# Kernel tuning notes

Measured on AMD Instinct MI355X. Metric: run time of the kernel, lower is better.

## Reference

```python
import math
import jax, jax.numpy as jnp
from jax import lax

D_MODEL = 2048
BATCH = 1
SEQ = 16384
DEPTH = 4

HEAD_DIM = 128
N_HEADS_A = D_MODEL // HEAD_DIM
N_HEADS_B = D_MODEL // HEAD_DIM
N_KV_GROUPS = 4
HEADS_PER_GROUP = N_HEADS_B // N_KV_GROUPS
D_FF = 4 * D_MODEL
N_A_LAYERS = DEPTH // 2
N_B_LAYERS = DEPTH - N_A_LAYERS
Q_BLOCK = 128
CMP_BLOCK = 32
CMP_STRIDE = 16
CMP_HIDDEN = 256
SEL_BLOCK = 64
N_SELECTED = 16
SEL_RATIO = SEL_BLOCK // CMP_STRIDE
WINDOW = 512
N_BUCKETS = 32
REL_MAX_DIST = 2048
ALPHA = (2.0 * DEPTH) ** 0.25
BETA = (8.0 * DEPTH) ** -0.25
LN_EPS = 1e-5
FORCED_SCORE = 1e4
NEG_BIG = -1e30


def layer_norm(x, g, b):
    xf = x.astype(jnp.float32)
    mu = jnp.mean(xf, axis=-1, keepdims=True)
    var = jnp.mean(jnp.square(xf - mu), axis=-1, keepdims=True)
    y = (xf - mu) * lax.rsqrt(var + LN_EPS)
    return (y * g + b).astype(x.dtype)


def masked_softmax(logits, mask):
    logits = jnp.where(mask, logits, NEG_BIG)
    m = jnp.max(logits, axis=-1, keepdims=True)
    e = jnp.where(mask, jnp.exp(logits - m), 0.0)
    return e / jnp.maximum(jnp.sum(e, axis=-1, keepdims=True), 1e-30)


def rel_bucket(dist):
    n = jnp.maximum(dist, 0)
    exact = N_BUCKETS // 2
    nf = jnp.maximum(n, 1).astype(jnp.float32)
    large = exact + (jnp.log(nf / exact) / math.log(REL_MAX_DIST / exact) * (N_BUCKETS - exact)).astype(jnp.int32)
    large = jnp.minimum(large, N_BUCKETS - 1)
    return jnp.where(n < exact, n, large)


def sq_relu_mlp(x, w1, w2):
    return jnp.square(jax.nn.relu(x @ w1)) @ w2


def fox_attention(x, w_in, b_f, w_o):
    B, S, _ = x.shape
    H, dh = N_HEADS_A, HEAD_DIM
    proj = x @ w_in
    q = proj[..., :H * dh].reshape(B, S, H, dh).transpose(0, 2, 1, 3) * (dh ** -0.5)
    k = proj[..., H * dh:2 * H * dh].reshape(B, S, H, dh).transpose(0, 2, 1, 3)
    v = proj[..., 2 * H * dh:3 * H * dh].reshape(B, S, H, dh).transpose(0, 2, 1, 3)
    log_f = jax.nn.log_sigmoid((proj[..., 3 * H * dh:] + b_f).astype(jnp.float32))
    cum = jnp.cumsum(log_f, axis=1).transpose(0, 2, 1)
    key_pos = jnp.arange(S)

    def block(i):
        t0 = i * Q_BLOCK
        t = t0 + jnp.arange(Q_BLOCK)
        qb = lax.dynamic_slice_in_dim(q, t0, Q_BLOCK, axis=2)
        cb = lax.dynamic_slice_in_dim(cum, t0, Q_BLOCK, axis=2)
        logits = jnp.einsum('bhqd,bhkd->bhqk', qb, k).astype(jnp.float32) + (cb[..., :, None] - cum[..., None, :])
        p = masked_softmax(logits, key_pos[None, :] <= t[:, None])
        o = jnp.einsum('bhqk,bhkd->bqhd', p.astype(v.dtype), v)
        return o.reshape(B, Q_BLOCK, H * dh)

    out = lax.map(block, jnp.arange(S // Q_BLOCK))
    out = out.transpose(1, 0, 2, 3).reshape(B, S, H * dh)
    return out @ w_o


def compress_blocks(kv_raw, pos, w1, w2):
    B, G, S, dh = kv_raw.shape
    chunks = kv_raw.reshape(B, G, S // CMP_STRIDE, CMP_STRIDE, dh)
    blocks = jnp.concatenate([chunks[:, :, :-1], chunks[:, :, 1:]], axis=3) + pos
    flat = blocks.reshape(B, G, blocks.shape[2], CMP_BLOCK * dh)
    return jax.nn.gelu(flat @ w1) @ w2


def shared_kv(h, kv_w, cmp_pos_k, cmp_pos_v, cmp_k_w1, cmp_k_w2, cmp_v_w1, cmp_v_w2):
    B, S, _ = h.shape
    kv = (h @ kv_w).reshape(B, S, 6, N_KV_GROUPS, HEAD_DIM).transpose(2, 0, 3, 1, 4)
    k_cmp = compress_blocks(kv[0], cmp_pos_k, cmp_k_w1, cmp_k_w2)
    v_cmp = compress_blocks(kv[1], cmp_pos_v, cmp_v_w1, cmp_v_w2)
    return k_cmp, v_cmp, kv[2], kv[3], kv[4], kv[5]


def nsa_attention(x, w_in, w_o, rel_bias, k_cmp, v_cmp, k_sel, v_sel, k_win, v_win):
    B, S, _ = x.shape
    H, G, R, dh = N_HEADS_B, N_KV_GROUPS, HEADS_PER_GROUP, HEAD_DIM
    proj = x @ w_in
    q = proj[..., :H * dh].reshape(B, S, G, R, dh).transpose(0, 2, 3, 1, 4) * (dh ** -0.5)
    gates = jax.nn.sigmoid(proj[..., H * dh:].astype(jnp.float32)).reshape(B, S, H, 3).astype(x.dtype)
    n_cmp = k_cmp.shape[2]
    n_sel_blocks = S // SEL_BLOCK
    n_top = min(N_SELECTED, n_sel_blocks)
    table = rel_bias.T.reshape(G, R, N_BUCKETS)
    cmp_end = jnp.arange(n_cmp) * CMP_STRIDE + CMP_BLOCK - 1
    k_win_p = jnp.pad(k_win, ((0, 0), (0, 0), (WINDOW, 0), (0, 0)))
    v_win_p = jnp.pad(v_win, ((0, 0), (0, 0), (WINDOW, 0), (0, 0)))
    b_idx = jnp.arange(B)[:, None, None, None]
    g_idx = jnp.arange(G)[:, None, None, None][None]
    g_idx = g_idx.reshape(1, G, 1, 1)
    gi = jnp.arange(G).reshape(1, G, 1, 1, 1)
    ri = jnp.arange(R).reshape(1, 1, R, 1, 1)
    j_blk = jnp.arange(n_sel_blocks)

    def block(i):
        t0 = i * Q_BLOCK
        t = t0 + jnp.arange(Q_BLOCK)
        qb = lax.dynamic_slice_in_dim(q, t0, Q_BLOCK, axis=3)
        d_c = t[:, None] - cmp_end[None, :]
        lg = jnp.einsum('bgrqd,bgnd->bgrqn', qb, k_cmp).astype(jnp.float32) + table[:, :, rel_bucket(d_c)]
        p_cmp = masked_softmax(lg, d_c >= 0)
        o_cmp = jnp.einsum('bgrqn,bgnd->bgrqd', p_cmp.astype(v_cmp.dtype), v_cmp)
        imp = jnp.pad(jnp.sum(p_cmp, axis=2), ((0, 0), (0, 0), (0, 0), (1, 1)))
        imp_sel = imp[..., :-1].reshape(B, G, Q_BLOCK, n_sel_blocks, SEL_RATIO).sum(-1) + imp[..., SEL_RATIO::SEL_RATIO]
        blk_t = t // SEL_BLOCK
        forced = (j_blk[None, :] == 0) | (j_blk[None, :] == blk_t[:, None]) | (j_blk[None, :] == blk_t[:, None] - 1)
        valid = j_blk[None, :] <= blk_t[:, None]
        score = jnp.where(forced, FORCED_SCORE, jnp.where(valid, imp_sel, -1.0))
        _, top = lax.top_k(score, n_top)
        tok = (top[..., None] * SEL_BLOCK + jnp.arange(SEL_BLOCK)).reshape(B, G, Q_BLOCK, n_top * SEL_BLOCK)
        ks = k_sel[b_idx, g_idx, tok]
        vs = v_sel[b_idx, g_idx, tok]
        d_s = t[:, None] - tok
        lg = jnp.einsum('bgrqd,bgqld->bgrql', qb, ks).astype(jnp.float32) + table[gi, ri, rel_bucket(d_s)[:, :, None]]
        p = masked_softmax(lg, (d_s >= 0)[:, :, None])
        o_sel = jnp.einsum('bgrql,bgqld->bgrqd', p.astype(vs.dtype), vs)
        kw = lax.dynamic_slice_in_dim(k_win_p, t0, WINDOW + Q_BLOCK, axis=2)
        vw = lax.dynamic_slice_in_dim(v_win_p, t0, WINDOW + Q_BLOCK, axis=2)
        s = t0 - WINDOW + jnp.arange(WINDOW + Q_BLOCK)
        d_w = t[:, None] - s[None, :]
        mask_w = (s[None, :] >= 0) & (d_w >= 0) & (d_w < WINDOW)
        lg = jnp.einsum('bgrqd,bgkd->bgrqk', qb, kw).astype(jnp.float32) + table[:, :, rel_bucket(d_w)]
        p = masked_softmax(lg, mask_w)
        o_win = jnp.einsum('bgrqk,bgkd->bgrqd', p.astype(vw.dtype), vw)
        to_bqhd = lambda o: o.transpose(0, 3, 1, 2, 4).reshape(B, Q_BLOCK, H, dh)
        g = lax.dynamic_slice_in_dim(gates, t0, Q_BLOCK, axis=1)
        out = g[..., 0:1] * to_bqhd(o_cmp) + g[..., 1:2] * to_bqhd(o_sel) + g[..., 2:3] * to_bqhd(o_win)
        return out.reshape(B, Q_BLOCK, H * dh)

    out = lax.map(block, jnp.arange(S // Q_BLOCK))
    out = out.transpose(1, 0, 2, 3).reshape(B, S, H * dh)
    return out @ w_o


def setup_inputs(seed: int = 0) -> dict:
    key = jax.random.key(seed)
    ks = jax.random.split(key, 24)
    D, dh, G = D_MODEL, HEAD_DIM, N_KV_GROUPS
    nrm = lambda k, shape, scale: jax.random.normal(k, shape, jnp.float32) * scale
    x = nrm(ks[0], (BATCH, SEQ, D), 1.0)
    fox_w_in = jnp.concatenate([
        nrm(ks[1], (N_A_LAYERS, D, 2 * N_HEADS_A * dh), D ** -0.5),
        nrm(ks[2], (N_A_LAYERS, D, N_HEADS_A * dh), BETA * D ** -0.5),
        nrm(ks[3], (N_A_LAYERS, D, N_HEADS_A), D ** -0.5),
    ], axis=-1)
    fox_b_f = 2.0 + nrm(ks[4], (N_A_LAYERS, N_HEADS_A), 1.0)
    fox_w_o = nrm(ks[5], (N_A_LAYERS, D, D), BETA * D ** -0.5)
    nsa_w_in = nrm(ks[6], (N_B_LAYERS, D, N_HEADS_B * dh + 3 * N_HEADS_B), D ** -0.5)
    nsa_w_o = nrm(ks[7], (N_B_LAYERS, D, D), BETA * D ** -0.5)
    slot_scale = jnp.array([1.0, BETA, 1.0, BETA, 1.0, BETA], jnp.float32)[None, :, None]
    kv_w = (nrm(ks[8], (D, 6, G * dh), D ** -0.5) * slot_scale).reshape(D, 6 * G * dh)
    cmp_pos_k = nrm(ks[9], (CMP_BLOCK, dh), 0.1)
    cmp_pos_v = nrm(ks[10], (CMP_BLOCK, dh), 0.1)
    cmp_k_w1 = nrm(ks[11], (CMP_BLOCK * dh, CMP_HIDDEN), (CMP_BLOCK * dh) ** -0.5)
    cmp_k_w2 = nrm(ks[12], (CMP_HIDDEN, dh), CMP_HIDDEN ** -0.5)
    cmp_v_w1 = nrm(ks[13], (CMP_BLOCK * dh, CMP_HIDDEN), (CMP_BLOCK * dh) ** -0.5)
    cmp_v_w2 = nrm(ks[14], (CMP_HIDDEN, dh), CMP_HIDDEN ** -0.5)
    rel_bias = nrm(ks[15], (N_BUCKETS, N_HEADS_B), 0.5)
    mlp_w1 = nrm(ks[16], (DEPTH, D, D_FF), D ** -0.5)
    mlp_w2 = nrm(ks[17], (DEPTH, D_FF, D), BETA * D_FF ** -0.5)
    ln1_g = 1.0 + nrm(ks[18], (DEPTH, D), 0.02)
    ln1_b = nrm(ks[19], (DEPTH, D), 0.02)
    ln2_g = 1.0 + nrm(ks[20], (DEPTH, D), 0.02)
    ln2_b = nrm(ks[21], (DEPTH, D), 0.02)
    return {"x": x, "fox_w_in": fox_w_in, "fox_b_f": fox_b_f, "fox_w_o": fox_w_o,
            "nsa_w_in": nsa_w_in, "nsa_w_o": nsa_w_o, "kv_w": kv_w,
            "cmp_pos_k": cmp_pos_k, "cmp_pos_v": cmp_pos_v,
            "cmp_k_w1": cmp_k_w1, "cmp_k_w2": cmp_k_w2, "cmp_v_w1": cmp_v_w1, "cmp_v_w2": cmp_v_w2,
            "rel_bias": rel_bias, "mlp_w1": mlp_w1, "mlp_w2": mlp_w2,
            "ln1_g": ln1_g, "ln1_b": ln1_b, "ln2_g": ln2_g, "ln2_b": ln2_b}


def reference(x, fox_w_in, fox_b_f, fox_w_o, nsa_w_in, nsa_w_o, kv_w,
              cmp_pos_k, cmp_pos_v, cmp_k_w1, cmp_k_w2, cmp_v_w1, cmp_v_w2,
              rel_bias, mlp_w1, mlp_w2, ln1_g, ln1_b, ln2_g, ln2_b):
    h = x
    kv = None
    for layer in range(DEPTH):
        if layer < N_A_LAYERS:
            mix = fox_attention(h, fox_w_in[layer], fox_b_f[layer], fox_w_o[layer])
        else:
            b = layer - N_A_LAYERS
            mix = nsa_attention(h, nsa_w_in[b], nsa_w_o[b], rel_bias, *kv)
        h = layer_norm(ALPHA * h + mix, ln1_g[layer], ln1_b[layer])
        h = layer_norm(ALPHA * h + sq_relu_mlp(h, mlp_w1[layer], mlp_w2[layer]), ln2_g[layer], ln2_b[layer])
        if layer == N_A_LAYERS - 1:
            kv = shared_kv(h, kv_w, cmp_pos_k, cmp_pos_v, cmp_k_w1, cmp_k_w2, cmp_v_w1, cmp_v_w2)
    return h
```

## Files before the change

kernel.hip:

```cpp
#include <hip/hip_runtime.h>
#include <hip/hip_cooperative_groups.h>
#include <hip/hip_fp16.h>
#include <cstdio>
#include <cstdint>
namespace cg = cooperative_groups;
namespace pg8 {
#define PG8_LAS __attribute__((address_space(3)))
typedef unsigned short bf16_t;
typedef short bf16x8 __attribute__((ext_vector_type(8)));
typedef float f32x4 __attribute__((ext_vector_type(4)));
typedef unsigned u32x4 __attribute__((ext_vector_type(4)));
constexpr int BM = 256, BK = 64, HALF = 128, HTB = HALF * BK * 2  , STAGE_BYTES = 8 * HTB, NXCD = 8, WGM = 8;

__host__ __device__ __forceinline__ int lds_byte(int r, int c) { const int st = (r >> 4) * 2 + (c >> 5), rr = r & 15, cc = c & 31, ob = rr * 64 + cc * 2; return st * 1024 + (ob ^ (((ob >> 9) & 1) << 5)); }
__host__ __device__ __forceinline__ void stage_rc(int b, int& R, int& C) { const int st = b / 1024, sb = b % 1024, swz = sb ^ (((sb >> 9) & 1) << 5); R = (st >> 1) * 16 + swz / 64; C = (st & 1) * 32 + (swz % 64) / 2; }
__host__ __device__ __forceinline__ int perm32(int rho) { const int n = rho >> 4, i = rho & 15; return 8 * (i >> 2) + 4 * n + (i & 3); }

struct Unit { int pm, pn; };
struct Gemm { const bf16_t* A; const bf16_t* Bt; int M, N, K, lda, ldb; };

struct StaticOrder {
    int nM, nN, nwg, G, c;
    __host__ __device__ void init(int M, int N, int G_, int c_) { nM = M / BM; nN = N / BM; nwg = nM * nN; G = G_; c = c_; }
    __host__ __device__ bool next(int i, Unit& u) const {
// ... 235 lines not shown
                    *(f32x4*)(out + off + bj * 128) = r0 * ALPHA_ + acc[ai][bj][m][0]; *(f32x4*)(out + off + bj * 128 + 4) = r1 * ALPHA_ + acc[ai][bj][m][1]; } }
    }
};
struct EpiRelu2 {
    static constexpr bool PERM = true, AFTER_DRAIN = false;
    bf16_t* O;
    __device__ __forceinline__ void operator()(const f32x4 (&acc)[2][2][4][2], const Unit& u, int wr, int wc, int fr, int fq) const {
        const int row0 = u.pm * 256 + wr * 64 + fr; const int c0 = u.pn * 256 + wc * 32 + 8 * fq;
#pragma unroll
        for (int ai = 0; ai < 2; ++ai)
#pragma unroll
            for (int m = 0; m < 4; ++m) { bf16_t* rowp = O + (size_t)(row0 + ai * 128 + m * 16) * FF + c0;
#pragma unroll
                for (int bj = 0; bj < 2; ++bj) { f32x4 a = acc[ai][bj][m][0], b = acc[ai][bj][m][1];
#pragma unroll
                    for (int e = 0; e < 4; ++e) { a[e] = fmaxf(a[e], 0.f); a[e] *= a[e]; b[e] = fmaxf(b[e], 0.f); b[e] *= b[e]; }
                    *(u32x4*)(rowp + bj * 128) = pack8bf(a, b); } }
    }
};
__device__ __forceinline__ int vt_pos(int ko) { return ((ko & 15) >> 2) * 8 + ((ko >> 4) << 2) + (ko & 3); }
struct EpiKV {
    static constexpr bool PERM = true, AFTER_DRAIN = false;
    bf16_t* kv; bf16_t* rawk; bf16_t* rawv; bf16_t* vt; bf16_t* kf;
    __device__ __forceinline__ void operator()(const f32x4 (&acc)[2][2][4][2], const Unit& u, int wr, int wc, int fr, int fq) const {
        const int row0 = u.pm * 256 + wr * 64 + fr;
#pragma unroll
        for (int bj = 0; bj < 2; ++bj) {
            const int cg_ = u.pn * 256 + bj * 128; const int slot = cg_ >> 9, g = (cg_ & 511) >> 7; const int d0 = wc * 32 + 8 * fq;
#pragma unroll
            for (int ai = 0; ai < 2; ++ai)
#pragma unroll
                for (int m = 0; m < 4; ++m) { const int row = row0 + ai * 128 + m * 16; const f32x4 a = acc[ai][bj][m][0], b = acc[ai][bj][m][1];
                    if (slot < 2) { bf16_t* dst = (slot == 0 ? rawk : rawv) + ((size_t)g * S_ + row) * 128 + d0; *(u32x4*)dst = pack8bf(a, b); }
                    else if (slot == 2) { const int blk = row >> 6, kin = row & 63;
                        *(u32x4*)(kf + ((size_t)((g * 256 + blk) * 16 + (kin >> 4) * 4 + wc)) * 512 + (fq * 16 + (kin & 15)) * 8) = pack8bf(a, b); }
                    else if (slot == 3) { const u32x4 w = pack8bf(a, b); const int blk = row >> 6, kin = row & 63, pos = vt_pos(kin & 31);
                        bf16_t* dst = vt + ((size_t)((g * 256 + blk) * 16 + (wc * 2 + (fq >> 1)) * 2 + (kin >> 5))) * 512 + ((pos >> 3) * 16 + (fq & 1) * 8) * 8 + (pos & 7);
                        dst[0] = (bf16_t)(w.x & 0xffffu); dst[8] = (bf16_t)(w.x >> 16); dst[16] = (bf16_t)(w.y & 0xffffu); dst[24] = (bf16_t)(w.y >> 16);
                        dst[32] = (bf16_t)(w.z & 0xffffu); dst[40] = (bf16_t)(w.z >> 16); dst[48] = (bf16_t)(w.w & 0xffffu); dst[56] = (bf16_t)(w.w >> 16); }
                    else { *(u32x4*)(kv + (size_t)row * NKV + cg_ + d0) = pack8bf(a, b); } }
        }
    }
};
struct EpiPart {
    static constexpr bool PERM = true, AFTER_DRAIN = false;
    float* P;
    __device__ __forceinline__ void operator()(const f32x4 (&acc)[2][2][4][2], const Unit& u, int wr, int wc, int fr, int fq) const {
        const int row0 = u.pm * 256 + wr * 64 + fr; const int c0 = wc * 32 + 8 * fq;
#pragma unroll
        for (int ai = 0; ai < 2; ++ai)
#pragma unroll
            for (int m = 0; m < 4; ++m) { float* rowp = P + (size_t)(row0 + ai * 128 + m * 16) * 256 + c0;
#pragma unroll
                for (int bj = 0; bj < 2; ++bj) { *(f32x4*)(rowp + bj * 128) = acc[ai][bj][m][0]; *(f32x4*)(rowp + bj * 128 + 4) = acc[ai][bj][m][1]; } }
    }
};

__device__ __forceinline__ unsigned f2bf(float f) { unsigned u = __builtin_bit_cast(unsigned, f); return (u + 0x7fffu + ((u >> 16) & 1u)) >> 16; }
__device__ __forceinline__ unsigned pk2(float lo, float hi) { return f2bf(lo) | (f2bf(hi) << 16); }
__device__ __forceinline__ float wave_sum(float v) {
#pragma unroll
    for (int o = 1; o < 64; o <<= 1) v += __shfl_xor(v, o);
    return v;
}
template <int CTRL> __device__ __forceinline__ float dppf(float v) { return __uint_as_float((unsigned)__builtin_amdgcn_update_dpp(0, (int)__float_as_uint(v), CTRL, 0xF, 0xF, true)); }
__device__ __forceinline__ float wave_max_fast(float v) {
    v = fmaxf(v, dppf<0xB1>(v)); v = fmaxf(v, dppf<0x4E>(v)); v = fmaxf(v, dppf<0x141>(v)); v = fmaxf(v, dppf<0x140>(v));
    const float a = __uint_as_float((unsigned)__builtin_amdgcn_readlane((int)__float_as_uint(v), 0)), b = __uint_as_float((unsigned)__builtin_amdgcn_readlane((int)__float_as_uint(v), 16));
    const float c = __uint_as_float((unsigned)__builtin_amdgcn_readlane((int)__float_as_uint(v), 32)), d = __uint_as_float((unsigned)__builtin_amdgcn_readlane((int)__float_as_uint(v), 48));
    return fmaxf(fmaxf(a, b), fmaxf(c, d));
}
__device__ __forceinline__ float wave_sum_fast(float v) {
    v += dppf<0xB1>(v); v += dppf<0x4E>(v); v += dppf<0x141>(v); v += dppf<0x140>(v);
    const float a = __uint_as_float((unsigned)__builtin_amdgcn_readlane((int)__float_as_uint(v), 0)), b = __uint_as_float((unsigned)__builtin_amdgcn_readlane((int)__float_as_uint(v), 16));
    const float c = __uint_as_float((unsigned)__builtin_amdgcn_readlane((int)__float_as_uint(v), 32)), d = __uint_as_float((unsigned)__builtin_amdgcn_readlane((int)__float_as_uint(v), 48));
    return (a + b) + (c + d);
}
__device__ __forceinline__ float wave_max(float v) {
#pragma unroll
    for (int o = 1; o < 64; o <<= 1) v = fmaxf(v, __shfl_xor(v, o));
    return v;
}
__device__ __forceinline__ void transpose_item(const float* W, int K, int ld, int ncols, bf16_t* WT, LAS float* scr, int item, int lane) {
    const int nblk = ncols / 32, kb = item / nblk, nb = item % nblk, k0 = 64 * kb, n0 = 32 * nb;
#pragma unroll 8
    for (int i = 0; i < 32; ++i) { const int kk = 2 * i + (lane >> 5); scr[kk * 33 + (lane & 31)] = W[(size_t)(k0 + kk) * ld + n0 + (lane & 31)]; }
    asm volatile("s_waitcnt lgkmcnt(0)" ::: "memory");
    const int c = lane & 7;
#pragma unroll
    for (int j = 0; j < 4; ++j) { const int n = (lane >> 3) + 8 * j; const LAS float* s = scr + (8 * c) * 33 + n;
        u32x4 o; o.x = pk2(s[0 * 33], s[1 * 33]); o.y = pk2(s[2 * 33], s[3 * 33]); o.z = pk2(s[4 * 33], s[5 * 33]); o.w = pk2(s[6 * 33], s[7 * 33]);
        *(u32x4*)(WT + (size_t)(n0 + n) * K + k0 + 8 * c) = o; }
    asm volatile("s_waitcnt lgkmcnt(0)" ::: "memory");
}
__device__ __forceinline__ int rel_bucket_dev(int n) {
    if (n < 16) return n;
    int lg = 16 + (int)(__logf((float)n / 16.0f) / 4.852030263919617f * 16.0f);
    return lg > 31 ? 31 : lg;
}

struct Params { const float* in[20]; float* out; unsigned char* ws; };
typedef const Params __attribute__((address_space(4)))* KP;
#define KARGS() ({ KP q_ = (KP)__builtin_amdgcn_kernarg_segment_ptr(); asm volatile("" : "+s"(q_)); q_; })
enum { I_X = 0, I_FOXWIN, I_FOXBF, I_FOXWO, I_NSAWIN, I_NSAWO, I_KVW, I_POSK, I_POSV, I_CK1, I_CK2, I_CV1, I_CV2, I_RELB, I_W1, I_W2, I_LN1G, I_LN1B, I_LN2G, I_LN2B };

__device__ __forceinline__ void prologue(KP p, LAS unsigned char* lds) {
    int tid_ = threadIdx.x; asm volatile("" : "+v"(tid_));
    const int tid = tid_, lane = tid & 63, wave = tid >> 6;
    const int gw = blockIdx.x * 8 + wave, NGW = gridDim.x * 8;
    LAS float* scr = (LAS float*)(lds + wave * 16384);
    unsigned char* ws = p->ws;
    long base = 0;
#define TR(src, K, ld, ncols, dst) do { const long n_ = (long)((K) / 64) * ((ncols) / 32); \
        for (long it = gw; it < n_; it += NGW) transpose_item((src), (K), (ld), (ncols), (dst), scr, (int)it, lane); } while (0)
    for (int L = 0; L < 2; ++L) {
        TR(p->in[I_FOXWIN] + (size_t)L * DM * 6160, DM, 6160, 6144, (bf16_t*)(ws + WS_WFOXIN) + (size_t)L * NFOX * DM);
        TR(p->in[I_FOXWO] + (size_t)L * DM * DM, DM, DM, DM, (bf16_t*)(ws + WS_WFOXO) + (size_t)L * DM * DM);
        TR(p->in[I_NSAWIN] + (size_t)L * DM * 2096, DM, 2096, 2048, (bf16_t*)(ws + WS_WNSAIN) + (size_t)L * NNSA * DM);
        TR(p->in[I_NSAWO] + (size_t)L * DM * DM, DM, DM, DM, (bf16_t*)(ws + WS_WNSAO) + (size_t)L * DM * DM);
    }
    TR(p->in[I_KVW], DM, NKV, NKV, (bf16_t*)(ws + WS_WKV));
    for (int L = 0; L < 4; ++L) {
        TR(p->in[I_W1] + (size_t)L * DM * FF, DM, FF, FF, (bf16_t*)(ws + WS_W1) + (size_t)L * FF * DM);
        TR(p->in[I_W2] + (size_t)L * FF * DM, FF, DM, DM, (bf16_t*)(ws + WS_W2) + (size_t)L * DM * FF);
    }
    TR(p->in[I_CK1], 4096, 256, 256, (bf16_t*)(ws + WS_WC1));
    TR(p->in[I_CV1], 4096, 256, 256, (bf16_t*)(ws + WS_WC1) + (size_t)256 * 4096);
#undef TR
    (void)base;
    const int gt = blockIdx.x * 512 + tid, NGT = gridDim.x * 512;
    for (int i = gt; i < 2 * 256 * DM; i += NGT) { const int L = i / (256 * DM), r = (i / DM) % 256, k = i % DM;
        const float v = r < 16 ? p->in[I_FOXWIN][(size_t)L * DM * 6160 + (size_t)k * 6160 + 6144 + r] : 0.f;
        ((bf16_t*)(ws + WS_WFOXIN))[(size_t)L * NFOX * DM + (size_t)(6144 + r) * DM + k] = (bf16_t)f2bf(v); }
    for (int i = gt; i < 2 * 256 * DM; i += NGT) { const int L = i / (256 * DM), r = (i / DM) % 256, k = i % DM;
        const float v = r < 48 ? p->in[I_NSAWIN][(size_t)L * DM * 2096 + (size_t)k * 2096 + 2048 + r] : 0.f;
        ((bf16_t*)(ws + WS_WNSAIN))[(size_t)L * NNSA * DM + (size_t)(2048 + r) * DM + k] = (bf16_t)f2bf(v); }
    { const f32x4* x4 = (const f32x4*)p->in[I_X]; u32x2* o = (u32x2*)(ws + WS_HBF);
      for (int i = gt; i < S_ * DM / 4; i += NGT) { const f32x4 v = x4[i]; u32x2 w; w.x = pk2(v[0], v[1]); w.y = pk2(v[2], v[3]); o[i] = w; } }
    { float* lut = (float*)(ws + WS_LUT);
      for (int i = gt; i < 16 * 2048; i += NGT) { const int h = i >> 11, d = i & 2047; lut[i] = p->in[I_RELB][rel_bucket_dev(d) * 16 + h]; } }
    { float* part = (float*)(ws + WS_CBP);
      for (int i = gt; i < 2 * 64 * 256; i += NGT) { const int mat = i / (64 * 256), ch = (i / 256) % 64, c = i % 256;
          const float* pos = p->in[mat ? I_POSV : I_POSK]; const float* w1 = p->in[mat ? I_CV1 : I_CK1]; float s = 0.f;
          for (int j = ch * 64; j < ch * 64 + 64; ++j) s += pos[j] * w1[(size_t)j * 256 + c];
          part[i] = s; } }
    if (gt < 64) ((unsigned*)(ws + WS_NRM))[gt] = 0u;
    { bf16_t* rk = (bf16_t*)(ws + WS_RAWK) + (size_t)4 * S_ * 128; bf16_t* rv = (bf16_t*)(ws + WS_RAWV) + (size_t)4 * S_ * 128;
      for (int i = gt; i < 32 * 128; i += NGT) { rk[i] = 0; rv[i] = 0; } }
}

__device__ __forceinline__ void ln_phase(const float* pre, const float* gam, const float* bet, float* h32, bf16_t* hbf) {
    int tid_ = threadIdx.x; asm volatile("" : "+v"(tid_));
    const int tid = tid_, lane = tid & 63, wave = tid >> 6;
    const int gw = blockIdx.x * 8 + wave, NGW = gridDim.x * 8;
    f32x4 nx[8];
    if (gw < S_) { const f32x4* xr = (const f32x4*)(pre + (size_t)gw * DM) + lane;
#pragma unroll
        for (int j = 0; j < 8; ++j) nx[j] = xr[64 * j]; }
#pragma nounroll
    for (int row = gw; row < S_; row += NGW) {
        f32x4 v[8]; float s = 0.f;
#pragma unroll
        for (int j = 0; j < 8; ++j) { v[j] = nx[j]; s += (v[j][0] + v[j][1]) + (v[j][2] + v[j][3]); }
        if (row + NGW < S_) { const f32x4* xr = (const f32x4*)(pre + (size_t)(row + NGW) * DM) + lane;
#pragma unroll
            for (int j = 0; j < 8; ++j) nx[j] = xr[64 * j]; }
        const float mean = wave_sum_fast(s) * (1.f / DM); float s2 = 0.f;
#pragma unroll
        for (int j = 0; j < 8; ++j) { v[j] = v[j] - mean; s2 += (v[j][0] * v[j][0] + v[j][1] * v[j][1]) + (v[j][2] * v[j][2] + v[j][3] * v[j][3]); }
        const float rstd = 1.f / sqrtf(wave_sum_fast(s2) * (1.f / DM) + LN_EPS_);
        f32x4* o4 = (f32x4*)(h32 + (size_t)row * DM) + lane; u32x2* o2 = (u32x2*)(hbf + (size_t)row * DM) + lane;
#pragma unroll
        for (int j = 0; j < 8; ++j) { const f32x4 g4 = ((const f32x4*)gam)[lane + 64 * j], b4 = ((const f32x4*)bet)[lane + 64 * j];
            const f32x4 y = v[j] * rstd * g4 + b4; o4[64 * j] = y; u32x2 w; w.x = pk2(y[0], y[1]); w.y = pk2(y[2], y[3]); o2[64 * j] = w; }
    }
}

__device__ __forceinline__ void scan_phase(KP p, LAS unsigned char* lds, bool do_cbias, int layer) {
    int tid_ = threadIdx.x; asm volatile("" : "+v"(tid_));
    const int tid = tid_; unsigned char* ws = p->ws;
    if (blockIdx.x < 16) {
        const int h = blockIdx.x; const float* fl = (const float*)(ws + WS_FLOG); float* cum = (float*)(ws + WS_CUM) + (size_t)h * S_;
        LAS float* sh = (LAS float*)lds;
        float loc[32]; float tot = 0.f;
#pragma unroll
        for (int i = 0; i < 32; ++i) { loc[i] = fl[(size_t)(tid * 32 + i) * 16 + h]; }
#pragma unroll
        for (int i = 0; i < 32; ++i) { tot += loc[i]; loc[i] = tot; }
        sh[tid] = tot; __syncthreads();
        for (int off = 1; off < 512; off <<= 1) { const float v = tid >= off ? sh[tid - off] : 0.f; __syncthreads(); sh[tid] += v; __syncthreads(); }
        const float excl = sh[tid] - tot;
#pragma unroll
        for (int i = 0; i < 32; ++i) cum[tid * 32 + i] = excl + loc[i];
        __syncthreads();
    } else if (blockIdx.x == 16) {
        if (do_cbias) {
        const float* part = (const float*)(ws + WS_CBP); float* cb = (float*)(ws + WS_CB);
        const int mat = tid >> 8, c = tid & 255; float s = 0.f;
        for (int ch = 0; ch < 64; ++ch) s += part[(mat * 64 + ch) * 256 + c];
        cb[tid] = s; }
    } else {
        const int nb = (int)gridDim.x - 17, b = (int)blockIdx.x - 17;
        const int h = tid & 15; float mq = 0.f, mk = 0.f;
        const bf16_t* Q = (const bf16_t*)(ws + WS_A); const bf16_t* K = Q + (size_t)S_ * DM;
        for (int t = b * 32 + (tid >> 4); t < S_; t += nb * 32) {
            const u32x4* qp = (const u32x4*)(Q + (size_t)t * DM + h * 128); const u32x4* kp = (const u32x4*)(K + (size_t)t * DM + h * 128);
            float sq = 0.f, sk = 0.f;
#pragma unroll 4
            for (int i = 0; i < 16; ++i) { const u32x4 a = qp[i], c = kp[i];
#pragma unroll
                for (int e = 0; e < 4; ++e) { const float q0 = __uint_as_float(a[e] << 16), q1 = __uint_as_float(a[e] & 0xffff0000u), k0 = __uint_as_float(c[e] << 16), k1 = __uint_as_float(c[e] & 0xffff0000u);
                    sq += q0 * q0 + q1 * q1; sk += k0 * k0 + k1 * k1; } }
            mq = fmaxf(mq, sq); mk = fmaxf(mk, sk);
        }
        mq = fmaxf(mq, __shfl_xor(mq, 16)); mq = fmaxf(mq, __shfl_xor(mq, 32)); mk = fmaxf(mk, __shfl_xor(mk, 16)); mk = fmaxf(mk, __shfl_xor(mk, 32));
        if ((tid & 63) < 16) { unsigned* nr = (unsigned*)(ws + WS_NRM) + (layer * 16 + h) * 2; atomicMax(nr, __float_as_uint(mq)); atomicMax(nr + 1, __float_as_uint(mk)); }
    }
}

__device__ __forceinline__ void cmp2_phase(KP p, LAS unsigned char* lds) {
    int tid_ = threadIdx.x; asm volatile("" : "+v"(tid_));
    const int tid = tid_; unsigned char* ws = p->ws;
    const int rr = tid >> 7, d = tid & 127;
    LAS float* hid = (LAS float*)lds;
    for (int it = blockIdx.x; it < 2 * 1024; it += gridDim.x) {
        const int mat = it >> 10, row0 = (it & 1023) * 4;
        const float* part = (const float*)(ws + WS_CPART) + (size_t)mat * 8 * 4096 * 256; const float* cb = (const float*)(ws + WS_CB) + mat * 256;
        __syncthreads();
#pragma unroll
// ... 95 lines not shown
    float carry = 0.f;
#define FL_LOAD(j) do { const int kb_ = (j) * 64; \
        sk0 = *(const bf16x8*)(a.K + (size_t)(kb_ + sr) * a.kstride + sc); sk1 = *(const bf16x8*)(a.K + (size_t)(kb_ + 32 + sr) * a.kstride + sc); \
        if (HASV) { sv0 = *(const bf16x8*)(a.V + (size_t)(kb_ + sr) * a.vstride + sc); sv1 = *(const bf16x8*)(a.V + (size_t)(kb_ + 32 + sr) * a.vstride + sc); } \
        if (MODE == 0) { if (tid < 64) sck = a.cum[kb_ + tid]; } } while (0)
#define FL_WRITE(buf) do { *(LAS bf16x8*)(K_lds + (buf) * SHM_K + kws) = sk0; *(LAS bf16x8*)(K_lds + (buf) * SHM_K + kws + 32 * 256) = sk1; \
        if (HASV) { *(LAS bf16x8*)(V_lds + (buf) * SHM_V + vst0) = sv0; *(LAS bf16x8*)(V_lds + (buf) * SHM_V + vst1) = sv1; } \
        if (MODE == 0) { if (tid < 64) ckb[(buf) * 64 + tid] = sck; } } while (0)
    __syncthreads();
    FL_LOAD(a.j_lo); FL_WRITE(0); __syncthreads();
#pragma nounroll
    for (int j = a.j_lo; j < a.j_hi; ++j) {
        const int buf = (j - a.j_lo) & 1; const int kb = j * 64;
        if (j + 1 < a.j_hi) FL_LOAD(j + 1);
        const bool act = (MODE != 0) || (kb <= a.t_w0 + 31);
        if (act) {
            f32x16 p0, p1;
            qkt(p0, p1, K_lds + buf * SHM_K, r32, hi, qr);
            if (MODE == 0) {
#pragma unroll
                for (int i = 0; i < 4; ++i) { const f32x4 c0 = *(const LAS f32x4*)(ckb + buf * 64 + 4 * hi + 8 * i), c1 = *(const LAS f32x4*)(ckb + buf * 64 + 32 + 4 * hi + 8 * i);
#pragma unroll
                    for (int e = 0; e < 4; ++e) { p0[4 * i + e] += a.cq - c0[e]; p1[4 * i + e] += a.cq - c1[e]; } }
                if (kb + 63 > a.t_w0) { const int dq = a.t_lane - kb - 4 * hi;
#pragma unroll
                    for (int r = 0; r < 16; ++r) { const int c = (r & 3) + 8 * (r >> 2); if (dq - c < 0) p0[r] = NEG; if (dq - c - 32 < 0) p1[r] = NEG; } }
            } else if (MODE == 1 || MODE == 2) {
                const int dq = a.t_lane - 16 * kb - 31 - 64 * hi;
#pragma unroll
                for (int r = 0; r < 16; ++r) { const int d0_ = dq - 16 * (r & 3) - 128 * (r >> 2), d1_ = d0_ - 512;
                    const unsigned i0 = (unsigned)d0_ < 2047u ? (unsigned)d0_ : 2047u, i1 = (unsigned)d1_ < 2047u ? (unsigned)d1_ : 2047u;
                    const float b0 = a.lut[i0], b1 = a.lut[i1];
                    p0[r] = d0_ >= 0 ? p0[r] + b0 : NEG; p1[r] = d1_ >= 0 ? p1[r] + b1 : NEG; }
            } else {
                const int dq = a.t_lane - kb - 4 * hi;
#pragma unroll
                for (int r = 0; r < 16; ++r) { const int d0_ = dq - ((r & 3) + 8 * (r >> 2)), d1_ = d0_ - 32;
                    const unsigned i0 = (unsigned)d0_ < 2047u ? (unsigned)d0_ : 2047u, i1 = (unsigned)d1_ < 2047u ? (unsigned)d1_ : 2047u;
                    const float b0 = a.lut[i0], b1 = a.lut[i1];
                    p0[r] = (unsigned)d0_ < 512u ? p0[r] + b0 : NEG; p1[r] = (unsigned)d1_ < 512u ? p1[r] + b1 : NEG; }
            }
            if (MODE == 1) { (void)online_sm(p0, p1, m, l); }
            else if (MODE == 2) {
                const float mnL = -m * L2E;
#pragma unroll
                for (int r = 0; r < 16; ++r) { p0[r] = __builtin_amdgcn_exp2f(fmaf(p0[r], L2E, mnL)) * inv_l; p1[r] = __builtin_amdgcn_exp2f(fmaf(p1[r], L2E, mnL)) * inv_l; }
                float a0[4], a1[4], x0[4], x1[4];
#pragma unroll
                for (int i = 0; i < 4; ++i) { a0[i] = (p0[4 * i] + p0[4 * i + 1]) + (p0[4 * i + 2] + p0[4 * i + 3]); a1[i] = (p1[4 * i] + p1[4 * i + 1]) + (p1[4 * i + 2] + p1[4 * i + 3]);
                    x0[i] = __shfl_xor(p0[4 * i + 3], 32); x1[i] = __shfl_xor(p1[4 * i + 3], 32); }
                __half* ip = a.imp + 16 * j + hi;
#pragma unroll
                for (int i = 0; i < 4; ++i) { const float e0 = hi ? x0[i] : (i ? x0[i > 0 ? i - 1 : 0] : carry); const float e1 = hi ? x1[i] : (i ? x1[i > 0 ? i - 1 : 0] : x0[3]);
                    ip[2 * i] = __float2half(a0[i] + e0); ip[8 + 2 * i] = __float2half(a1[i] + e1); }
                carry = x1[3];
                bf16x8 pa0, pa1, pa2, pa3; p_to_frags(p0, p1, pa0, pa1, pa2, pa3);
                pv_tile(o, vb0 + buf * SHM_V, pa0, pa1, pa2, pa3);
            } else {
                const float alpha = online_sm(p0, p1, m, l);
                if (__any(alpha < 1.f)) { if (hi == 0) al_l[r32] = alpha; asm volatile("s_waitcnt lgkmcnt(0)" ::: "memory");
#pragma unroll
                    for (int d_ = 0; d_ < 4; ++d_)
#pragma unroll
                        for (int r = 0; r < 16; ++r) o[d_][r] *= al_l[crow(r, hi)]; }
                bf16x8 pa0, pa1, pa2, pa3; p_to_frags(p0, p1, pa0, pa1, pa2, pa3);
                pv_tile(o, vb0 + buf * SHM_V, pa0, pa1, pa2, pa3);
            }
        }
        if (j + 1 < a.j_hi) FL_WRITE(buf ^ 1);
        __syncthreads();
    }
#undef FL_LOAD
#undef FL_WRITE
}

__device__ __forceinline__ void fox_attn_phase(KP p, LAS unsigned char* lds, int layer) {
    const int wid = __builtin_amdgcn_readfirstlane(threadIdx.x >> 6);
    unsigned char* ws = p->ws;
    const bf16_t* Q = (const bf16_t*)(ws + WS_A); const bf16_t* K = Q + (size_t)S_ * DM; const bf16_t* V = K + (size_t)S_ * DM; bf16_t* O = (bf16_t*)(V + (size_t)S_ * DM);
    const float* cumall = (const float*)(ws + WS_CUM);
    const unsigned* nrm = (const unsigned*)(ws + WS_NRM) + layer * 32;
    LAS float* li_l = (LAS float*)(lds + L_WS) + wid * 64;
    LAS int* jl = (LAS int*)(lds + L_CK + 1024);
    for (int I = blockIdx.x; I < 1024; I += gridDim.x) {
        const int kk = I >> 8, qbi = (I >> 4) & 63, h = ((I & 15) + 5 * kk) & 15;
        const int c_ = qbi & 15; const int qb = kk == 0 ? 63 - c_ : (kk == 1 ? c_ : (kk == 2 ? 47 - c_ : 16 + c_));
        {
            int tid_ = threadIdx.x; asm volatile("" : "+v"(tid_));
            const int lane = tid_ & 63, r32 = lane & 31, hi = lane >> 5;
            const int t_w0 = qb * 256 + wid * 32, t_lane = t_w0 + r32;
            const float* cum = cumall + (size_t)h * S_;
            const float B2 = 2.f * sqrtf(__uint_as_float(nrm[h * 2]) * __uint_as_float(nrm[h * 2 + 1])) * 1.01f;
            const float T = cum[qb * 256] + 110.f + B2;
            __syncthreads();
            { const bool ok = (tid_ < qb * 4 + 4) && (cum[64 * (tid_ < 256 ? tid_ : 0) + 63] <= T);
              const unsigned long long bm = __ballot(ok);
              if (lane == 0) jl[wid] = bm ? wid * 64 + (__ffsll((long long)bm) - 1) : (1 << 30); }
            __syncthreads();
            int j_lo = jl[0];
#pragma unroll
            for (int w = 1; w < 8; ++w) j_lo = min(j_lo, jl[w]);
            j_lo = __builtin_amdgcn_readfirstlane(j_lo);
            if (j_lo > qb * 4) j_lo = qb * 4;
            bf16x8 qr[8];
#pragma unroll
            for (int d0 = 0; d0 < 8; ++d0) qr[d0] = *(const bf16x8*)(Q + (size_t)t_lane * DM + h * 128 + d0 * 16 + hi * 8);
            FL a; a.K = K + h * 128; a.V = V + h * 128; a.kstride = DM; a.vstride = DM; a.j_lo = j_lo; a.j_hi = qb * 4 + 4;
            a.cum = cum; a.cq = cum[t_lane]; a.t_lane = t_lane; a.t_w0 = t_w0; a.lut = nullptr; a.imp = nullptr;
            float m = -1e30f, l = 0.f; f32x16 o[4];
#pragma unroll
            for (int d_ = 0; d_ < 4; ++d_)
#pragma unroll
                for (int r = 0; r < 16; ++r) o[d_][r] = 0.f;
            flash_loop<0>(lds, a, qr, m, l, o, 0.f);
            if (hi == 0) li_l[r32] = l; asm volatile("s_waitcnt lgkmcnt(0)" ::: "memory");
            bf16_t* Ow = O + (size_t)t_w0 * DM + h * 128;
            int lo_ = 4 * hi * DM + r32; asm volatile("" : "+v"(lo_));
#pragma unroll
            for (int r = 0; r < 16; ++r) { const int orow = crow(r, hi); const float rli = __builtin_amdgcn_rcpf(li_l[orow]);
#pragma unroll
                for (int d0 = 0; d0 < 4; ++d0) { const float v = o[d0][r] * rli; const float vn = __shfl_xor(v, 1);
                    if ((r32 & 1) == 0) *(unsigned*)(Ow + (lo_ + ((r & 3) + 8 * (r >> 2)) * DM + d0 * 32)) = cvt_pk_bf16(v, vn); } }
        }
    }
}

__device__ __forceinline__ void nsa_attn_phase(KP p, LAS unsigned char* lds) {
    const int tid = threadIdx.x, wid = __builtin_amdgcn_readfirstlane(tid >> 6);
    unsigned char* ws = p->ws;
    const bf16_t* Q = (const bf16_t*)(ws + WS_A); bf16_t* attn = (bf16_t*)(ws + WS_A) + (size_t)S_ * DM; __half* imp = (__half*)(ws + WS_A + 128 * MiB);
    float* partial = (float*)(ws + WS_PRE); const float* gates = (const float*)(ws + WS_GATE);
    const bf16_t* kv = (const bf16_t*)(ws + WS_KV); const bf16_t* kc = (const bf16_t*)(ws + WS_KC); const bf16_t* vc = (const bf16_t*)(ws + WS_VC);
    const bf16_t* vt = (const bf16_t*)(ws + WS_VT); const bf16_t* kfr = (const bf16_t*)(ws + WS_KF); const float* lutg = (const float*)(ws + WS_LUT);
    LAS float* lut = (LAS float*)(lds + L_LUT);
    LAS float* li_l = (LAS float*)(lds + L_WS) + wid * 64;
    const float NEG = -__builtin_inff();
    int g_loaded = -1;
    for (int it = blockIdx.x; it < 1024; it += gridDim.x) {
        const int g = it & 3, tile = 2 * (it >> 3) + ((it >> 2) & 1);
        if (g != g_loaded) {
            __syncthreads();
            for (int i = tid; i < 4 * 2048; i += 512) lut[i] = lutg[g * 4 * 2048 + i];
            __syncthreads();
            g_loaded = g;
        }
        {
            const int t0 = tile * 64;
            {
                const int r = wid & 3, th = wid >> 2, h = g * 4 + r;
                int tid_ = threadIdx.x; asm volatile("" : "+v"(tid_));
                const int lane = tid_ & 63, r32 = lane & 31, hi = lane >> 5;
                const int t_w0 = t0 + 32 * th, t_lane = t_w0 + r32;
                bf16x8 qr[8];
#pragma unroll
                for (int d0 = 0; d0 < 8; ++d0) qr[d0] = *(const bf16x8*)(Q + (size_t)t_lane * DM + h * 128 + d0 * 16 + hi * 8);
                const float g0 = gates[(size_t)t_lane * 48 + h * 3 + 0], g2 = gates[(size_t)t_lane * 48 + h * 3 + 2];
                FL a; a.K = kc + (size_t)g * 1024 * 128; a.V = vc + (size_t)g * 1024 * 128; a.kstride = 128; a.vstride = 128; a.j_lo = 0; a.j_hi = (t0 / 16 + 2) / 64 + 1;
                a.cum = nullptr; a.cq = 0.f; a.t_lane = t_lane; a.t_w0 = t_w0; a.lut = lut + r * 2048; a.imp = imp + ((size_t)h * S_ + t_lane) * 256;
                float m = -1e30f, l = 0.f; f32x16 o[4];
#pragma unroll
                for (int d_ = 0; d_ < 4; ++d_)
#pragma unroll
                    for (int rr = 0; rr < 16; ++rr) o[d_][rr] = 0.f;
                flash_loop<1>(lds, a, qr, m, l, o, 0.f);
                const float inv_l = l > 0.f ? 1.f / l : 0.f;
                flash_loop<2>(lds, a, qr, m, l, o, inv_l);
                float* Pw = partial + (size_t)t_w0 * DM + h * 128;
                int lo_ = 4 * hi * DM + r32; asm volatile("" : "+v"(lo_));
                if (hi == 0) li_l[r32] = g0; asm volatile("s_waitcnt lgkmcnt(0)" ::: "memory");
#pragma unroll
                for (int rr = 0; rr < 16; ++rr) { const int orow = crow(rr, hi); const float f = li_l[orow];
#pragma unroll
                    for (int d0 = 0; d0 < 4; ++d0) Pw[lo_ + ((rr & 3) + 8 * (rr >> 2)) * DM + d0 * 32] = o[d0][rr] * f; }
                a.K = kv + 4 * 512 + g * 128; a.V = kv + 5 * 512 + g * 128; a.kstride = NKV; a.vstride = NKV; a.j_lo = tile >= 8 ? tile - 8 : 0; a.j_hi = tile + 1;
                m = -1e30f; l = 0.f;
#pragma unroll
                for (int d_ = 0; d_ < 4; ++d_)
#pragma unroll
                    for (int rr = 0; rr < 16; ++rr) o[d_][rr] = 0.f;
                flash_loop<3>(lds, a, qr, m, l, o, 0.f);
                asm volatile("s_waitcnt lgkmcnt(0)" ::: "memory");
                int lo2_ = 4 * hi * DM + r32; asm volatile("" : "+v"(lo2_));
                if (hi == 0) li_l[r32] = g2 * (l > 0.f ? 1.f / l : 0.f); asm volatile("s_waitcnt lgkmcnt(0)" ::: "memory");
#pragma unroll
                for (int rr = 0; rr < 16; ++rr) { const int orow = crow(rr, hi); const float f = li_l[orow];
#pragma unroll
                    for (int d0 = 0; d0 < 4; ++d0) { float* pp = Pw + (lo2_ + ((rr & 3) + 8 * (rr >> 2)) * DM + d0 * 32); *pp = *pp + o[d0][rr] * f; } }
            }
            __syncthreads();
            LAS int* selbuf = (LAS int*)(lds + L_END);
            LAS unsigned* bmw = (LAS unsigned*)(lds + L_END + 4096) + wid * 8;
            LAS unsigned char* listw = (LAS unsigned char*)(lds + L_END + 4096 + 256) + wid * 256;
#pragma nounroll
            for (int tt = 0; tt < 8; ++tt) {
                int tid_ = threadIdx.x; asm volatile("" : "+v"(tid_));
                const int lane = tid_ & 63;
                const int t = t0 + 8 * wid + tt; const int blk = tile;
                float sc[4] = {0.f, 0.f, 0.f, 0.f};
#pragma unroll
                for (int r = 0; r < 4; ++r) { const u32x2 raw = *(const u32x2*)(imp + ((size_t)(g * 4 + r) * S_ + t) * 256 + lane * 4);
                    sc[0] += __half2float(__ushort_as_half((unsigned short)(raw.x & 0xffffu))); sc[1] += __half2float(__ushort_as_half((unsigned short)(raw.x >> 16)));
                    sc[2] += __half2float(__ushort_as_half((unsigned short)(raw.y & 0xffffu))); sc[3] += __half2float(__ushort_as_half((unsigned short)(raw.y >> 16))); }
#pragma unroll
                for (int e = 0; e < 4; ++e) { const int j = lane * 4 + e; const bool forced = (j == 0) | (j == blk) | (j == blk - 1);
                    sc[e] = forced ? 1e4f : (j <= blk ? sc[e] : -1.f); }
                int mysel = -1;
#pragma nounroll
// ... 266 lines not shown
```

Before: 10.16 ms.

## Defer weight conversion into layer-0 attention via atomic work queue

The prologue now transposes and converts only the first layer's fox input-projection weights. All other weight matrices are converted by blocks pulling chunks from a global atomic queue, interleaved with layer-0 fox attention tiles and drained after the attention loop. Attention tiles are also handed out dynamically through an atomic counter in longest-first order instead of a static strided assignment, and the transpose tile is widened to 64 columns with vectorized loads. This hides weight conversion behind the compute-bound attention and balances load across blocks, at the cost of extra barriers and atomics per tile and a dependence on every converted weight being ready before later phases use it.

```diff
diff --git a/kernel.hip b/kernel.hip
--- a/kernel.hip
+++ b/kernel.hip
@@ -341,14 +341,17 @@
     return v;
 }
 __device__ __forceinline__ void transpose_item(const float* W, int K, int ld, int ncols, bf16_t* WT, LAS float* scr, int item, int lane) {
-    const int nblk = ncols / 32, kb = item / nblk, nb = item % nblk, k0 = 64 * kb, n0 = 32 * nb;
-#pragma unroll 8
-    for (int i = 0; i < 32; ++i) { const int kk = 2 * i + (lane >> 5); scr[kk * 33 + (lane & 31)] = W[(size_t)(k0 + kk) * ld + n0 + (lane & 31)]; }
+    const int nblk = ncols / 64, kb = item / nblk, nb = item % nblk, k0 = 64 * kb, n0 = 64 * nb;
+    f32x4 v[16];
+#pragma unroll
+    for (int i = 0; i < 16; ++i) v[i] = *(const f32x4*)(W + (size_t)(k0 + 4 * i + (lane >> 4)) * ld + n0 + (lane & 15) * 4);
+#pragma unroll
+    for (int i = 0; i < 16; ++i) { LAS float* d = scr + (4 * i + (lane >> 4)) * 65 + (lane & 15) * 4; d[0] = v[i][0]; d[1] = v[i][1]; d[2] = v[i][2]; d[3] = v[i][3]; }
     asm volatile("s_waitcnt lgkmcnt(0)" ::: "memory");
     const int c = lane & 7;
 #pragma unroll
-    for (int j = 0; j < 4; ++j) { const int n = (lane >> 3) + 8 * j; const LAS float* s = scr + (8 * c) * 33 + n;
-        u32x4 o; o.x = pk2(s[0 * 33], s[1 * 33]); o.y = pk2(s[2 * 33], s[3 * 33]); o.z = pk2(s[4 * 33], s[5 * 33]); o.w = pk2(s[6 * 33], s[7 * 33]);
+    for (int j = 0; j < 8; ++j) { const int n = (lane >> 3) + 8 * j; const LAS float* s = scr + (8 * c) * 65 + n;
+        u32x4 o; o.x = pk2(s[0 * 65], s[1 * 65]); o.y = pk2(s[2 * 65], s[3 * 65]); o.z = pk2(s[4 * 65], s[5 * 65]); o.w = pk2(s[6 * 65], s[7 * 65]);
         *(u32x4*)(WT + (size_t)(n0 + n) * K + k0 + 8 * c) = o; }
     asm volatile("s_waitcnt lgkmcnt(0)" ::: "memory");
 }
@@ -363,30 +366,57 @@
 #define KARGS() ({ KP q_ = (KP)__builtin_amdgcn_kernarg_segment_ptr(); asm volatile("" : "+s"(q_)); q_; })
 enum { I_X = 0, I_FOXWIN, I_FOXBF, I_FOXWO, I_NSAWIN, I_NSAWO, I_KVW, I_POSK, I_POSV, I_CK1, I_CK2, I_CV1, I_CV2, I_RELB, I_W1, I_W2, I_LN1G, I_LN1B, I_LN2G, I_LN2B };
 
+constexpr int NCV_ITEMS = 44032, NCV_CHUNKS = NCV_ITEMS / 8;
+__device__ __forceinline__ void convert_item(KP p, LAS float* scr, int r, int lane) {
+    unsigned char* ws = p->ws; const float* src = nullptr; bf16_t* dst = nullptr; int K = DM, ld = DM, nc = DM; bool hit = false;
+#define CV(n_, s_, K_, ld_, nc_, d_) if (!hit) { if (r < (n_)) { src = (s_); K = (K_); ld = (ld_); nc = (nc_); dst = (d_); hit = true; } else r -= (n_); }
+    CV(1024, p->in[I_FOXWO], DM, DM, DM, (bf16_t*)(ws + WS_WFOXO))
+    CV(4096, p->in[I_W1], DM, FF, FF, (bf16_t*)(ws + WS_W1))
+    CV(4096, p->in[I_W2], FF, DM, DM, (bf16_t*)(ws + WS_W2))
+    CV(3072, p->in[I_FOXWIN] + (size_t)DM * 6160, DM, 6160, 6144, (bf16_t*)(ws + WS_WFOXIN) + (size_t)NFOX * DM)
+    CV(1024, p->in[I_FOXWO] + (size_t)DM * DM, DM, DM, DM, (bf16_t*)(ws + WS_WFOXO) + (size_t)DM * DM)
+    CV(4096, p->in[I_W1] + (size_t)DM * FF, DM, FF, FF, (bf16_t*)(ws + WS_W1) + (size_t)FF * DM)
+    CV(4096, p->in[I_W2] + (size_t)FF * DM, FF, DM, DM, (bf16_t*)(ws + WS_W2) + (size_t)DM * FF)
+    CV(1536, p->in[I_KVW], DM, NKV, NKV, (bf16_t*)(ws + WS_WKV))
+    CV(256, p->in[I_CK1], 4096, 256, 256, (bf16_t*)(ws + WS_WC1))
+    CV(256, p->in[I_CV1], 4096, 256, 256, (bf16_t*)(ws + WS_WC1) + (size_t)256 * 4096)
+    CV(1024, p->in[I_NSAWIN], DM, 2096, 2048, (bf16_t*)(ws + WS_WNSAIN))
+    CV(1024, p->in[I_NSAWO], DM, DM, DM, (bf16_t*)(ws + WS_WNSAO))
+    CV(4096, p->in[I_W1] + (size_t)2 * DM * FF, DM, FF, FF, (bf16_t*)(ws + WS_W1) + (size_t)2 * FF * DM)
+    CV(4096, p->in[I_W2] + (size_t)2 * FF * DM, FF, DM, DM, (bf16_t*)(ws + WS_W2) + (size_t)2 * DM * FF)
+    CV(1024, p->in[I_NSAWIN] + (size_t)DM * 2096, DM, 2096, 2048, (bf16_t*)(ws + WS_WNSAIN) + (size_t)NNSA * DM)
+    CV(1024, p->in[I_NSAWO] + (size_t)DM * DM, DM, DM, DM, (bf16_t*)(ws + WS_WNSAO) + (size_t)DM * DM)
+    CV(4096, p->in[I_W1] + (size_t)3 * DM * FF, DM, FF, FF, (bf16_t*)(ws + WS_W1) + (size_t)3 * FF * DM)
+    CV(4096, p->in[I_W2] + (size_t)3 * FF * DM, FF, DM, DM, (bf16_t*)(ws + WS_W2) + (size_t)3 * DM * FF)
+#undef CV
+    if (hit) transpose_item(src, K, ld, nc, dst, scr, r, lane);
+}
+__device__ __forceinline__ void pull_convert(KP p, LAS unsigned char* lds, int quota) {
+    int tid_ = threadIdx.x; asm volatile("" : "+v"(tid_));
+    const int lane = tid_ & 63, wave = tid_ >> 6;
+    LAS float* scr = (LAS float*)(lds + wave * 16896); LAS int* slot = (LAS int*)(lds + 135168 + 64);
+    unsigned* qh = (unsigned*)(p->ws + WS_NRM) + 66;
+    for (int n = 0; quota < 0 || n < quota; ++n) {
+        __syncthreads();
+        if (tid_ == 0) *slot = (int)atomicAdd(qh, 1u);
+        __syncthreads();
+        const int c = __builtin_amdgcn_readfirstlane(*slot);
+        if (c >= NCV_CHUNKS) break;
+        convert_item(p, scr, c * 8 + wave, lane);
+    }
+    __syncthreads();
+}
+
 __device__ __forceinline__ void prologue(KP p, LAS unsigned char* lds) {
     int tid_ = threadIdx.x; asm volatile("" : "+v"(tid_));
     const int tid = tid_, lane = tid & 63, wave = tid >> 6;
     const int gw = blockIdx.x * 8 + wave, NGW = gridDim.x * 8;
-    LAS float* scr = (LAS float*)(lds + wave * 16384);
+    LAS float* scr = (LAS float*)(lds + wave * 16896);
     unsigned char* ws = p->ws;
-    long base = 0;
-#define TR(src, K, ld, ncols, dst) do { const long n_ = (long)((K) / 64) * ((ncols) / 32); \
+#define TR(src, K, ld, ncols, dst) do { const long n_ = (long)((K) / 64) * ((ncols) / 64); \
         for (long it = gw; it < n_; it += NGW) transpose_item((src), (K), (ld), (ncols), (dst), scr, (int)it, lane); } while (0)
-    for (int L = 0; L < 2; ++L) {
-        TR(p->in[I_FOXWIN] + (size_t)L * DM * 6160, DM, 6160, 6144, (bf16_t*)(ws + WS_WFOXIN) + (size_t)L * NFOX * DM);
-        TR(p->in[I_FOXWO] + (size_t)L * DM * DM, DM, DM, DM, (bf16_t*)(ws + WS_WFOXO) + (size_t)L * DM * DM);
-        TR(p->in[I_NSAWIN] + (size_t)L * DM * 2096, DM, 2096, 2048, (bf16_t*)(ws + WS_WNSAIN) + (size_t)L * NNSA * DM);
-        TR(p->in[I_NSAWO] + (size_t)L * DM * DM, DM, DM, DM, (bf16_t*)(ws + WS_WNSAO) + (size_t)L * DM * DM);
-    }
-    TR(p->in[I_KVW], DM, NKV, NKV, (bf16_t*)(ws + WS_WKV));
-    for (int L = 0; L < 4; ++L) {
-        TR(p->in[I_W1] + (size_t)L * DM * FF, DM, FF, FF, (bf16_t*)(ws + WS_W1) + (size_t)L * FF * DM);
-        TR(p->in[I_W2] + (size_t)L * FF * DM, FF, DM, DM, (bf16_t*)(ws + WS_W2) + (size_t)L * DM * FF);
-    }
-    TR(p->in[I_CK1], 4096, 256, 256, (bf16_t*)(ws + WS_WC1));
-    TR(p->in[I_CV1], 4096, 256, 256, (bf16_t*)(ws + WS_WC1) + (size_t)256 * 4096);
+    TR(p->in[I_FOXWIN], DM, 6160, 6144, (bf16_t*)(ws + WS_WFOXIN));
 #undef TR
-    (void)base;
     const int gt = blockIdx.x * 512 + tid, NGT = gridDim.x * 512;
     for (int i = gt; i < 2 * 256 * DM; i += NGT) { const int L = i / (256 * DM), r = (i / DM) % 256, k = i % DM;
         const float v = r < 16 ? p->in[I_FOXWIN][(size_t)L * DM * 6160 + (size_t)k * 6160 + 6144 + r] : 0.f;
@@ -403,7 +433,7 @@
           const float* pos = p->in[mat ? I_POSV : I_POSK]; const float* w1 = p->in[mat ? I_CV1 : I_CK1]; float s = 0.f;
           for (int j = ch * 64; j < ch * 64 + 64; ++j) s += pos[j] * w1[(size_t)j * 256 + c];
           part[i] = s; } }
-    if (gt < 64) ((unsigned*)(ws + WS_NRM))[gt] = 0u;
+    if (gt < 128) ((unsigned*)(ws + WS_NRM))[gt] = 0u;
     { bf16_t* rk = (bf16_t*)(ws + WS_RAWK) + (size_t)4 * S_ * 128; bf16_t* rv = (bf16_t*)(ws + WS_RAWV) + (size_t)4 * S_ * 128;
       for (int i = gt; i < 32 * 128; i += NGT) { rk[i] = 0; rv[i] = 0; } }
 }
@@ -665,9 +695,18 @@
     const unsigned* nrm = (const unsigned*)(ws + WS_NRM) + layer * 32;
     LAS float* li_l = (LAS float*)(lds + L_WS) + wid * 64;
     LAS int* jl = (LAS int*)(lds + L_CK + 1024);
-    for (int I = blockIdx.x; I < 1024; I += gridDim.x) {
-        const int kk = I >> 8, qbi = (I >> 4) & 63, h = ((I & 15) + 5 * kk) & 15;
-        const int c_ = qbi & 15; const int qb = kk == 0 ? 63 - c_ : (kk == 1 ? c_ : (kk == 2 ? 47 - c_ : 16 + c_));
+    unsigned* qhead = (unsigned*)(ws + WS_NRM) + 64 + layer;
+    LAS int* islot = (LAS int*)(lds + 135168 + 96);
+    int nit = 0;
+    for (;;) {
+        __syncthreads();
+        if (threadIdx.x == 0) *islot = (int)atomicAdd(qhead, 1u);
+        __syncthreads();
+        const int I = __builtin_amdgcn_readfirstlane(*islot);
+        if (I >= 1024) break;
+        if (layer == 0 && nit > 0) pull_convert(p, lds, 7);
+        ++nit;
+        const int qb = 63 - (I >> 4), h = I & 15;
         {
             int tid_ = threadIdx.x; asm volatile("" : "+v"(tid_));
             const int lane = tid_ & 63, r32 = lane & 31, hi = lane >> 5;
@@ -706,6 +745,7 @@
                     if ((r32 & 1) == 0) *(unsigned*)(Ow + (lo_ + ((r & 3) + 8 * (r >> 2)) * DM + d0 * 32)) = cvt_pk_bf16(v, vn); } }
         }
     }
+    if (layer == 0) pull_convert(p, lds, -1);
 }
 
 __device__ __forceinline__ void nsa_attn_phase(KP p, LAS unsigned char* lds) {
```

Measured after the change: 9.981 ms. No clear change (-1.7%).
